# Kernel optimization log

Hardware: AMD Instinct MI355X
Metric: run time of the kernel (lower is better)

Reference implementation:

```python
"""Hybrid decoder layer (Griffin-style parallel gated merge of two token mixers, wrapped in a Conformer macaron FFN pair).

Per layer (pre-RMSNorm, plain residual adds):
  x = x + 1/2 * SwiGLU_1(RMSNorm(x))
  x = x + Mixer(RMSNorm(x))
  x = x + 1/2 * SwiGLU_2(RMSNorm(x))
then a final RMSNorm.
Mixer: one combined input projection whose columns are partitioned into
  [attn q | attn k | attn v | mLSTM q | mLSTM k | mLSTM v | mLSTM o | mLSTM i | mLSTM f | gate A | gate B]
  branch A: causal sliding-window (128) grouped-query attention with rotary and learned per-head sinks, banded 128-blocks
  branch B: chunkwise-parallel mLSTM matrix memory (exp input gate, sigmoid forget gate, max stabiliser), causal short conv on q/k, per-head norm, output gate
  each branch projected to D_MODEL, merged by per-channel sigmoid gates, then one output projection.
Input x: (BATCH, SEQ, D_MODEL) float32. Output: (BATCH, SEQ, D_MODEL).
"""
import jax, jax.numpy as jnp
from jax import lax
import numpy as np

D_MODEL = 1024
BATCH = 4
SEQ = 8192
DEPTH = 1

ATT_HEADS = 16
ATT_KV_HEADS = 4
ATT_HEAD_DIM = 64
ATT_WINDOW = 128
ATT_BLOCK = 128
ROPE_THETA = 10000.0
MLSTM_HEADS = 4
MLSTM_V_DIM = D_MODEL // MLSTM_HEADS
MLSTM_QK_DIM = MLSTM_V_DIM // 2
MLSTM_CHUNK = 128
MLSTM_CONV = 4
D_FF = 2816
RMS_EPS = 1e-5

ATT_Q_W = ATT_HEADS * ATT_HEAD_DIM
ATT_KV_W = ATT_KV_HEADS * ATT_HEAD_DIM
ML_QK_W = MLSTM_HEADS * MLSTM_QK_DIM
ML_V_W = MLSTM_HEADS * MLSTM_V_DIM
SPLITS = (ATT_Q_W, ATT_KV_W, ATT_KV_W, ML_QK_W, ML_QK_W, ML_V_W, ML_V_W,
          MLSTM_HEADS, MLSTM_HEADS, D_MODEL, D_MODEL)
IN_PROJ_W = sum(SPLITS)


def rms_norm(x, g):
    xf = x.astype(jnp.float32)
    y = xf * lax.rsqrt(jnp.mean(xf * xf, axis=-1, keepdims=True) + RMS_EPS)
    return (y * g.astype(jnp.float32)).astype(x.dtype)


def swiglu(h, w_gate, w_up, w_down):
    return (jax.nn.silu(h @ w_gate) * (h @ w_up)) @ w_down


def rope(x):
    half = x.shape[-1] // 2
    pos = jnp.arange(x.shape[1], dtype=jnp.float32)
    inv_freq = ROPE_THETA ** (-jnp.arange(half, dtype=jnp.float32) / half)
    ang = pos[:, None] * inv_freq[None, :]
    cos = jnp.cos(ang)[None, :, None, :]
    sin = jnp.sin(ang)[None, :, None, :]
    xf = x.astype(jnp.float32)
    x1, x2 = xf[..., :half], xf[..., half:]
    return jnp.concatenate([x1 * cos - x2 * sin, x2 * cos + x1 * sin], axis=-1).astype(x.dtype)


def sliding_window_attention(q, k, v, sinks):
    B, S = q.shape[0], q.shape[1]
    nb = S // ATT_BLOCK
    G = ATT_HEADS // ATT_KV_HEADS
    qb = q.reshape(B, nb, ATT_BLOCK, ATT_KV_HEADS, G, ATT_HEAD_DIM)

    def with_prev(t):
        tb = t.reshape(B, nb, ATT_BLOCK, ATT_KV_HEADS, ATT_HEAD_DIM)
        prev = jnp.pad(tb[:, :-1], ((0, 0), (1, 0), (0, 0), (0, 0), (0, 0)))
        return jnp.concatenate([prev, tb], axis=2)

    kb, vb = with_prev(k), with_prev(v)
    scores = jnp.einsum('bnqhgd,bnkhd->bnhgqk', qb, kb,
                        preferred_element_type=jnp.float32) * (ATT_HEAD_DIM ** -0.5)
    qi = jnp.arange(ATT_BLOCK)[:, None]
    kj = jnp.arange(2 * ATT_BLOCK)[None, :]
    rel = qi + ATT_BLOCK - kj
    band = (rel >= 0) & (rel < ATT_WINDOW)
    key_pos = jnp.arange(nb)[:, None, None] * ATT_BLOCK + kj[None] - ATT_BLOCK
    mask = band[None] & (key_pos >= 0)
    scores = jnp.where(mask[None, :, None, None], scores, -jnp.inf)
    sink = sinks.astype(jnp.float32).reshape(ATT_KV_HEADS, G)[None, None, :, :, None, None]
    m = jnp.maximum(scores.max(axis=-1, keepdims=True), sink)
    p = jnp.exp(scores - m)
    denom = p.sum(axis=-1, keepdims=True) + jnp.exp(sink - m)
    p = (p / denom).astype(v.dtype)
    out = jnp.einsum('bnhgqk,bnkhd->bnqhgd', p, vb)
    return out.reshape(B, S, ATT_Q_W)


def causal_depthwise_conv(x, w, b):
    K, C = w.shape
    y = lax.conv_general_dilated(x, w[:, None, :].astype(x.dtype), window_strides=(1,),
                                 padding=[(K - 1, 0)],
                                 dimension_numbers=('NWC', 'WIO', 'NWC'),
                                 feature_group_count=C)
    return y + b


def mlstm_chunkwise(q, k, v, i_pre, f_pre):
    B, S, H, Dk = q.shape
    Dv = v.shape[-1]
    L = MLSTM_CHUNK
    nc = S // L
    f32 = jnp.float32

    def chunks(t):
        return jnp.moveaxis(t.astype(f32).reshape(B, nc, L, H, -1), 3, 1)

    qc = chunks(q)
    kc = chunks(k) * (Dk ** -0.5)
    vc = chunks(v)
    ig = jnp.moveaxis(i_pre.astype(f32).reshape(B, nc, L, H), 3, 1)
    logf = jax.nn.log_sigmoid(jnp.moveaxis(f_pre.astype(f32).reshape(B, nc, L, H), 3, 1))
    b = jnp.cumsum(logf, axis=-1)
    b_end = b[..., -1]

    w_end = b_end[..., None] - b + ig
    m_loc = w_end.max(axis=-1)
    a = jnp.exp(w_end - m_loc[..., None])
    dC = jnp.einsum('bhclv,bhcld->bhcvd', a[..., None] * vc, kc)
    dn = jnp.einsum('bhcl,bhcld->bhcd', a, kc)

    def step(carry, inp):
        C, n, m = carry
        dC_c, dn_c, m_loc_c, b_end_c = inp
        m_new = jnp.maximum(b_end_c + m, m_loc_c)
        s_old = jnp.exp(b_end_c + m - m_new)
        s_new = jnp.exp(m_loc_c - m_new)
        C_new = s_old[..., None, None] * C + s_new[..., None, None] * dC_c
        n_new = s_old[..., None] * n + s_new[..., None] * dn_c
        return (C_new, n_new, m_new), (C, n, m)

    init = (jnp.zeros((B, H, Dv, Dk), f32), jnp.zeros((B, H, Dk), f32), jnp.zeros((B, H), f32))
    xs = (jnp.moveaxis(dC, 2, 0), jnp.moveaxis(dn, 2, 0),
          jnp.moveaxis(m_loc, 2, 0), jnp.moveaxis(b_end, 2, 0))
    _, (C_prev, n_prev, m_prev) = lax.scan(step, init, xs)
    C_prev = jnp.moveaxis(C_prev, 0, 2)
    n_prev = jnp.moveaxis(n_prev, 0, 2)
    m_prev = jnp.moveaxis(m_prev, 0, 2)

    causal = jnp.tril(jnp.ones((L, L), dtype=bool))
    log_d = jnp.where(causal, b[..., :, None] - b[..., None, :] + ig[..., None, :], -jnp.inf)
    log_inter = b + m_prev[..., None]
    m_t = jnp.maximum(log_d.max(axis=-1), log_inter)
    s = jnp.einsum('bhcld,bhcsd->bhcls', qc, kc) * jnp.exp(log_d - m_t[..., None])
    inter = jnp.exp(log_inter - m_t)
    num = (jnp.einsum('bhcls,bhcsv->bhclv', s, vc)
           + inter[..., None] * jnp.einsum('bhcld,bhcvd->bhclv', qc, C_prev))
    den = s.sum(axis=-1) + inter * jnp.einsum('bhcld,bhcd->bhcl', qc, n_prev)
    h = num / jnp.maximum(jnp.abs(den), jnp.exp(-m_t))[..., None]
    return jnp.moveaxis(h, 1, 3).reshape(B, S, H * Dv).astype(q.dtype)


def hybrid_mixer(h, w_in, b_i, b_f, attn_sinks, conv_w, conv_b, head_norm,
                 w_att, w_mlstm, w_out):
    B, S, _ = h.shape
    z = h @ w_in
    idx = np.cumsum(SPLITS)[:-1].tolist()
    q_a, k_a, v_a, q_m, k_m, v_m, o_m, i_m, f_m, g_a, g_m = jnp.split(z, idx, axis=-1)

    q_a = rope(q_a.reshape(B, S, ATT_HEADS, ATT_HEAD_DIM))
    k_a = rope(k_a.reshape(B, S, ATT_KV_HEADS, ATT_HEAD_DIM))
    v_a = v_a.reshape(B, S, ATT_KV_HEADS, ATT_HEAD_DIM)
    y_a = sliding_window_attention(q_a, k_a, v_a, attn_sinks) @ w_att

    qk = jax.nn.silu(causal_depthwise_conv(jnp.concatenate([q_m, k_m], axis=-1), conv_w, conv_b))
    q_m, k_m = qk[..., :ML_QK_W], qk[..., ML_QK_W:]
    h_m = mlstm_chunkwise(q_m.reshape(B, S, MLSTM_HEADS, MLSTM_QK_DIM),
                          k_m.reshape(B, S, MLSTM_HEADS, MLSTM_QK_DIM),
                          v_m.reshape(B, S, MLSTM_HEADS, MLSTM_V_DIM),
                          i_m + b_i, f_m + b_f)
    h_m = rms_norm(h_m.reshape(B, S, MLSTM_HEADS, MLSTM_V_DIM),
                   head_norm.reshape(MLSTM_HEADS, MLSTM_V_DIM)).reshape(B, S, ML_V_W)
    y_m = (jax.nn.sigmoid(o_m) * h_m) @ w_mlstm

    y = jax.nn.sigmoid(g_a) * y_a + jax.nn.sigmoid(g_m) * y_m
    return y @ w_out


def setup_inputs(seed: int = 0) -> dict:
    key = jax.random.key(seed)
    ks = jax.random.split(key, 24)
    f32 = jnp.float32

    def nrm(k, shape, scale):
        return jax.random.normal(k, shape, f32) * scale

    def gain(k, shape):
        return 1.0 + 0.02 * jax.random.normal(k, shape, f32)

    L = DEPTH
    return {
        "x": jax.random.normal(ks[0], (BATCH, SEQ, D_MODEL), f32),
        "ffn1_norm": gain(ks[1], (L, D_MODEL)),
        "ffn1_w_gate": nrm(ks[2], (L, D_MODEL, D_FF), D_MODEL ** -0.5),
        "ffn1_w_up": nrm(ks[3], (L, D_MODEL, D_FF), D_MODEL ** -0.5),
        "ffn1_w_down": nrm(ks[4], (L, D_FF, D_MODEL), D_FF ** -0.5),
        "mix_norm": gain(ks[5], (L, D_MODEL)),
        "w_in": nrm(ks[6], (L, D_MODEL, IN_PROJ_W), D_MODEL ** -0.5),
        "b_i": nrm(ks[7], (L, MLSTM_HEADS), 0.1),
        "b_f": jnp.linspace(3.0, 6.0, MLSTM_HEADS, dtype=f32)[None, :] + nrm(ks[8], (L, MLSTM_HEADS), 0.1),
        "attn_sinks": nrm(ks[9], (L, ATT_HEADS), 1.0),
        "conv_w": nrm(ks[10], (L, MLSTM_CONV, 2 * ML_QK_W), MLSTM_CONV ** -0.5),
        "conv_b": nrm(ks[11], (L, 2 * ML_QK_W), 0.01),
        "head_norm": gain(ks[12], (L, ML_V_W)),
        "w_att": nrm(ks[13], (L, ATT_Q_W, D_MODEL), ATT_Q_W ** -0.5),
        "w_mlstm": nrm(ks[14], (L, ML_V_W, D_MODEL), ML_V_W ** -0.5),
        "w_out": nrm(ks[15], (L, D_MODEL, D_MODEL), D_MODEL ** -0.5),
        "ffn2_norm": gain(ks[16], (L, D_MODEL)),
        "ffn2_w_gate": nrm(ks[17], (L, D_MODEL, D_FF), D_MODEL ** -0.5),
        "ffn2_w_up": nrm(ks[18], (L, D_MODEL, D_FF), D_MODEL ** -0.5),
        "ffn2_w_down": nrm(ks[19], (L, D_FF, D_MODEL), D_FF ** -0.5),
        "final_norm": gain(ks[20], (D_MODEL,)),
    }


def reference(x, ffn1_norm, ffn1_w_gate, ffn1_w_up, ffn1_w_down, mix_norm, w_in, b_i, b_f,
              attn_sinks, conv_w, conv_b, head_norm, w_att, w_mlstm, w_out,
              ffn2_norm, ffn2_w_gate, ffn2_w_up, ffn2_w_down, final_norm):
    for l in range(DEPTH):
        x = x + 0.5 * swiglu(rms_norm(x, ffn1_norm[l]), ffn1_w_gate[l], ffn1_w_up[l], ffn1_w_down[l])
        x = x + hybrid_mixer(rms_norm(x, mix_norm[l]), w_in[l], b_i[l], b_f[l], attn_sinks[l],
                             conv_w[l], conv_b[l], head_norm[l], w_att[l], w_mlstm[l], w_out[l])
        x = x + 0.5 * swiglu(rms_norm(x, ffn2_norm[l]), ffn2_w_gate[l], ffn2_w_up[l], ffn2_w_down[l])
    return rms_norm(x, final_norm)
```

## Files before the change

kernel.hip:

```cpp
#include <hip/hip_runtime.h>
#include <hip/hip_cooperative_groups.h>
#include <cstdio>
#include <cstdint>
#include <cmath>
namespace cg = cooperative_groups;

#ifndef MK_PER_PHASE_LAUNCH
#define MK_PER_PHASE_LAUNCH 0
#endif

namespace pg8 {
#define PG8_LAS __attribute__((address_space(3)))
typedef unsigned short bf16_t;
typedef short bf16x8 __attribute__((ext_vector_type(8)));
typedef float f32x4 __attribute__((ext_vector_type(4)));
typedef unsigned u32x4 __attribute__((ext_vector_type(4)));
constexpr int BM = 256, BK = 64, HALF = 128, HTB = HALF * BK * 2, STAGE_BYTES = 8 * HTB, NXCD = 8, WGM = 8;

__host__ __device__ __forceinline__ int lds_byte(int r, int c) { const int st = (r >> 4) * 2 + (c >> 5), rr = r & 15, cc = c & 31, ob = rr * 64 + cc * 2; return st * 1024 + (ob ^ (((ob >> 9) & 1) << 5)); }
__host__ __device__ __forceinline__ void stage_rc(int b, int& R, int& C) { const int st = b / 1024, sb = b % 1024, swz = sb ^ (((sb >> 9) & 1) << 5); R = (st >> 1) * 16 + swz / 64; C = (st & 1) * 32 + (swz % 64) / 2; }
__host__ __device__ __forceinline__ int perm32(int rho) { const int n = rho >> 4, i = rho & 15; return 8 * (i >> 2) + 4 * n + (i & 3); }

struct Unit { int pm, pn, kind; };
struct Gemm { const bf16_t* A0; const bf16_t* A1; const bf16_t* B0; const bf16_t* B1; int lda, K; };
// ... 9 lines not shown
    }
};
struct PairOrder {
    StaticOrder so;
    __host__ __device__ bool next(int i, Unit& u) const { if (!so.next(i >> 1, u)) return false; u.kind = i & 1; return true; }
};

__device__ __forceinline__ unsigned cvt_pk_bf16(float lo, float hi) { unsigned r; asm volatile("v_cvt_pk_bf16_f32 %0, %1, %2" : "=v"(r) : "v"(lo), "v"(hi)); return r; }
__device__ __forceinline__ float bf_lo(unsigned w) { return __uint_as_float(w << 16); }
__device__ __forceinline__ float bf_hi(unsigned w) { return __uint_as_float(w & 0xffff0000u); }
__device__ __forceinline__ float sigmoid_den(float x) { return 1.0f + __expf(-x); }


struct EpiBf16 {
    bf16_t* O; int ldc;
    __device__ __forceinline__ bool operator()(f32x4 (&acc)[2][2][4][2], const Unit& u, int wr, int wc, int fr, int fq) const {
        const int row0 = u.pm * BM + wr * 64 + fr, col0 = u.pn * BM + wc * 32 + 8 * fq;
#pragma unroll
        for (int ai = 0; ai < 2; ++ai)
#pragma unroll
            for (int m = 0; m < 4; ++m) { bf16_t* rowp = O + (size_t)(row0 + ai * HALF + m * 16) * ldc + col0;
#pragma unroll
                for (int bj = 0; bj < 2; ++bj) { const f32x4 v0 = acc[ai][bj][m][0], v1 = acc[ai][bj][m][1];
                    u32x4 w; w.x = cvt_pk_bf16(v0[0], v0[1]); w.y = cvt_pk_bf16(v0[2], v0[3]); w.z = cvt_pk_bf16(v1[0], v1[1]); w.w = cvt_pk_bf16(v1[2], v1[3]);
                    *(u32x4*)(rowp + bj * HALF) = w; } }
        return true;
    }
};
struct EpiSwiGLU {
    bf16_t* O; int ldc;
    __device__ __forceinline__ bool operator()(f32x4 (&acc)[2][2][4][2], const Unit& u, int wr, int wc, int fr, int fq) const {
        const int row0 = u.pm * BM + wr * 64 + fr, col0 = u.pn * HALF + wc * 32 + 8 * fq;
#pragma unroll
        for (int ai = 0; ai < 2; ++ai)
#pragma unroll
            for (int m = 0; m < 4; ++m) { bf16_t* rowp = O + (size_t)(row0 + ai * HALF + m * 16) * ldc + col0;
                float r[8];
#pragma unroll
                for (int n = 0; n < 2; ++n)
#pragma unroll
                    for (int e = 0; e < 4; ++e) { const float g = acc[ai][0][m][n][e], up = acc[ai][1][m][n][e]; r[4 * n + e] = g * __builtin_amdgcn_rcpf(1.0f + __expf(-g)) * up; }
                u32x4 w; w.x = cvt_pk_bf16(r[0], r[1]); w.y = cvt_pk_bf16(r[2], r[3]); w.z = cvt_pk_bf16(r[4], r[5]); w.w = cvt_pk_bf16(r[6], r[7]);
                *(u32x4*)rowp = w; }
        return true;
    }
};
struct EpiResid {
    const float* base; float* out; int ldc; float alpha;
    __device__ __forceinline__ bool operator()(f32x4 (&acc)[2][2][4][2], const Unit& u, int wr, int wc, int fr, int fq) const {
        const int row0 = u.pm * BM + wr * 64 + fr, col0 = u.pn * BM + wc * 32 + 8 * fq;
#pragma unroll
        for (int ai = 0; ai < 2; ++ai)
#pragma unroll
            for (int m = 0; m < 4; ++m) { const size_t off = (size_t)(row0 + ai * HALF + m * 16) * ldc + col0;
#pragma unroll
                for (int bj = 0; bj < 2; ++bj)
#pragma unroll
                    for (int n = 0; n < 2; ++n) { const f32x4 b = *(const f32x4*)(base + off + bj * HALF + 4 * n); *(f32x4*)(out + off + bj * HALF + 4 * n) = b + acc[ai][bj][m][n] * alpha; } }
        return true;
    }
};
struct EpiZG {
    bf16_t* O; int ldc; u32x4* GR; u32x4* GS;
    __device__ __forceinline__ bool operator()(f32x4 (&acc)[2][2][4][2], const Unit& u, int wr, int wc, int fr, int fq) const {
        if (u.pn < 18) {
            const int row0 = u.pm * BM + wr * 64 + fr, col0 = u.pn * BM + wc * 32 + 8 * fq;
#pragma unroll
            for (int ai = 0; ai < 2; ++ai)
#pragma unroll
                for (int m = 0; m < 4; ++m) { bf16_t* rowp = O + (size_t)(row0 + ai * HALF + m * 16) * ldc + col0;
#pragma unroll
                    for (int bj = 0; bj < 2; ++bj) { const f32x4 v0 = acc[ai][bj][m][0], v1 = acc[ai][bj][m][1];
                        u32x4 w; w.x = cvt_pk_bf16(v0[0], v0[1]); w.y = cvt_pk_bf16(v0[2], v0[3]); w.z = cvt_pk_bf16(v1[0], v1[1]); w.w = cvt_pk_bf16(v1[2], v1[3]);
                        *(u32x4*)(rowp + bj * HALF) = w; } }
        } else {
            const int t = u.pn - 18; const size_t base = (size_t)(u.pm * 8 + t) * 8 * 512 + threadIdx.x;
#pragma unroll
            for (int ai = 0; ai < 2; ++ai)
#pragma unroll
                for (int m = 0; m < 4; ++m) { float rho[8], sm[8];
#pragma unroll
                    for (int n = 0; n < 2; ++n)
#pragma unroll
                        for (int e = 0; e < 4; ++e) { const float da = sigmoid_den(acc[ai][0][m][n][e]), dm = sigmoid_den(acc[ai][1][m][n][e]); const float s = __builtin_amdgcn_rcpf(dm); sm[4 * n + e] = s; rho[4 * n + e] = dm * __builtin_amdgcn_rcpf(da); }
                    u32x4 wr_, ws_; wr_.x = cvt_pk_bf16(rho[0], rho[1]); wr_.y = cvt_pk_bf16(rho[2], rho[3]); wr_.z = cvt_pk_bf16(rho[4], rho[5]); wr_.w = cvt_pk_bf16(rho[6], rho[7]);
                    ws_.x = cvt_pk_bf16(sm[0], sm[1]); ws_.y = cvt_pk_bf16(sm[2], sm[3]); ws_.z = cvt_pk_bf16(sm[4], sm[5]); ws_.w = cvt_pk_bf16(sm[6], sm[7]);
                    GR[base + (size_t)(ai * 4 + m) * 512] = wr_; GS[base + (size_t)(ai * 4 + m) * 512] = ws_; }
        }
        return true;
    }
};
struct EpiMix {
    bf16_t* Y; int ldy; const u32x4* GR; const u32x4* GS;
    __device__ __forceinline__ bool operator()(f32x4 (&acc)[2][2][4][2], const Unit& u, int wr, int wc, int fr, int fq) const {
        const int row0 = u.pm * BM + wr * 64 + fr, col0 = u.pn * BM + wc * 32 + 8 * fq;
        const u32x4* G = u.kind == 0 ? GR : GS;
#pragma unroll
        for (int ai = 0; ai < 2; ++ai)
#pragma unroll
            for (int m = 0; m < 4; ++m) { const size_t off = (size_t)(row0 + ai * HALF + m * 16) * ldy + col0;
#pragma unroll
                for (int bj = 0; bj < 2; ++bj) {
                    const u32x4 gv = G[(size_t)((u.pm * 8 + 2 * u.pn + bj) * 8 + ai * 4 + m) * 512 + threadIdx.x];
                    const float f[8] = {bf_lo(gv.x), bf_hi(gv.x), bf_lo(gv.y), bf_hi(gv.y), bf_lo(gv.z), bf_hi(gv.z), bf_lo(gv.w), bf_hi(gv.w)};
                    if (u.kind == 0) {
#pragma unroll
                        for (int n = 0; n < 2; ++n)
#pragma unroll
                            for (int e = 0; e < 4; ++e) acc[ai][bj][m][n][e] *= f[4 * n + e];
                    } else {
                        float r[8];
// ... 103 lines not shown
typedef unsigned short bf16;
typedef float f32x4 __attribute__((ext_vector_type(4)));
typedef unsigned u32x4 __attribute__((ext_vector_type(4)));
typedef unsigned u32x2 __attribute__((ext_vector_type(2)));
#define LAS __attribute__((address_space(3)))

constexpr int BATCH = 4, SEQ = 8192, T = BATCH * SEQ, D = 1024, FF = 2816, NGU = 2 * FF, ZP = 4608, ZN = 6656, INW = 6664;
constexpr int ZQA = 0, ZKA = 1024, ZVA = 1280, ZQM = 1536, ZKM = 2048, ZVM = 2560, ZOM = 3584, ZGA = 4608, ZGM = 5632;
constexpr float RMS_EPS = 1e-5f;
constexpr size_t MiB = (size_t)1 << 20;
constexpr size_t WS_WA = 0, WS_WP = 17 * MiB, WS_ROPE = 23 * MiB, WS_GATE = 25 * MiB, WS_MISC = 26 * MiB, WS_HA = 28 * MiB, WS_Z = 92 * MiB, WS_GR = 380 * MiB, WS_GS = 444 * MiB, WS_END = 508 * MiB;
constexpr size_t WA_GU = 0, WA_DN = 11 * MiB;
constexpr int LDS_BYTES = 147456;
constexpr int NPHASE = 14;

struct Args {
    const float* in[21]; float* out; unsigned char* ws; float inv_freq[32]; int ph_lo, ph_hi;
};

__device__ __forceinline__ unsigned f2bf(float f) { unsigned u = __builtin_bit_cast(unsigned, f); return (u + 0x7fffu + ((u >> 16) & 1u)) >> 16; }
typedef float f32x2_t __attribute__((ext_vector_type(2)));
typedef __bf16 bf16x2_t __attribute__((ext_vector_type(2)));
__device__ __forceinline__ unsigned pk2(float lo, float hi) { return __builtin_bit_cast(unsigned, __builtin_convertvector((f32x2_t){lo, hi}, bf16x2_t)); }
__device__ __forceinline__ float bf2f(bf16 b) { return __uint_as_float((unsigned)b << 16); }
__device__ __forceinline__ float wave_sum(float v) {
#pragma unroll
    for (int o = 1; o < 64; o <<= 1) v += __shfl_xor(v, o);
    return v;
}

__device__ __forceinline__ void transpose_item(const float* W, int pitch, int src_col0, int K, bf16* WT, int dst_row0, int k0, LAS float* scr, int lane) {
    typedef float f32x2v __attribute__((ext_vector_type(2)));
#pragma unroll 8
    for (int i = 0; i < 32; ++i) { const int kk = 2 * i + (lane >> 5), cc = 2 * (lane & 31); const f32x2v v = *(const f32x2v*)(W + (size_t)(k0 + kk) * pitch + src_col0 + cc); scr[kk * 65 + cc] = v.x; scr[kk * 65 + cc + 1] = v.y; }
    asm volatile("s_waitcnt lgkmcnt(0)" ::: "memory");
    const int c = lane & 7;
#pragma unroll
    for (int j = 0; j < 8; ++j) { const int n = (lane >> 3) + 8 * j; const LAS float* s = scr + (8 * c) * 65 + n;
        u32x4 o; o.x = pk2(s[0 * 65], s[1 * 65]); o.y = pk2(s[2 * 65], s[3 * 65]); o.z = pk2(s[4 * 65], s[5 * 65]); o.w = pk2(s[6 * 65], s[7 * 65]);
        *(u32x4*)(WT + (size_t)(dst_row0 + n) * K + k0 + 8 * c) = o; }
    asm volatile("s_waitcnt lgkmcnt(0)" ::: "memory");
}
__device__ __forceinline__ void convert_weight(const float* W, int pitch, int K, int nblk, bf16* WT, int mode, int gw, int NGW, LAS float* scr, int lane) {
    const int nitems = (K / 64) * nblk;
    for (int it = gw; it < nitems; it += NGW) {
        const int kb = it / nblk, nb = it % nblk; int src = 64 * nb, dst = 64 * nb;
        if (mode == 1) dst = 256 * (src >> 7) + (src & 127);
        else if (mode == 2) dst = 256 * (src >> 7) + (src & 127) + 128;
        else if (mode == 3) { if (dst >= 4608) { const int rel = dst - 4608, t = rel >> 8, w = rel & 255; src = 4616 + ((w & 128) ? 1024 : 0) + 128 * t + (w & 127); } }
        transpose_item(W, pitch, src, K, WT, dst, 64 * kb, scr, lane);
    }
}

__device__ __forceinline__ void norm_row(const float* xrow, const float* gain, bf16* orow, int lane, f32x4 (&v)[4]) {
    const f32x4* xr = (const f32x4*)xrow + lane; const f32x4* gr = (const f32x4*)gain + lane;
    float s = 0.f;
#pragma unroll
    for (int j = 0; j < 4; ++j) { v[j] = xr[64 * j]; s += (v[j].x * v[j].x + v[j].y * v[j].y) + (v[j].z * v[j].z + v[j].w * v[j].w); }
    const float rstd = 1.0f / sqrtf(wave_sum(s) * (1.0f / D) + RMS_EPS);
    unsigned long long* o8 = (unsigned long long*)orow + lane;
#pragma unroll
    for (int j = 0; j < 4; ++j) { const f32x4 g = gr[64 * j]; v[j] = v[j] * rstd * g;
        o8[64 * j] = (unsigned long long)pk2(v[j].x, v[j].y) | ((unsigned long long)pk2(v[j].z, v[j].w) << 32); }
}

namespace mm {
typedef short bf16x8 __attribute__((ext_vector_type(8)));
typedef short s16x4 __attribute__((ext_vector_type(4)));
typedef short v4i16_t __attribute__((ext_vector_type(4)));
typedef float f32x16 __attribute__((ext_vector_type(16)));
typedef float f32x8 __attribute__((ext_vector_type(8)));
typedef __bf16 bfv8 __attribute__((ext_vector_type(8)));
#define MFMA32(a, b, c) __builtin_amdgcn_mfma_f32_32x32x16_bf16((a), (b), (c), 0, 0, 0)
constexpr int PQ = 272, PV = 528;
__device__ __forceinline__ s16x4 vtr(const LAS unsigned char* p) { return __builtin_bit_cast(s16x4, __builtin_amdgcn_ds_read_tr16_b64_v4i16((LAS v4i16_t*)p)); }
__device__ __forceinline__ bf16x8 rowread(const LAS unsigned char* img, int pitch, int r0, int k0, int lane) { return *(const LAS bf16x8*)(img + (r0 + (lane & 31)) * pitch + (k0 + 8 * (lane >> 5)) * 2); }
template <bool PERM> __device__ __forceinline__ bf16x8 trread(const LAS unsigned char* img, int pitch, int k0, int c0, int lane) {
    const int h = lane >> 5, blk = (lane >> 4) & 1, q = (lane & 15) >> 2, p = lane & 3;
    const int rlo = PERM ? k0 + 4 * h + q : k0 + 8 * h + q, rhi = PERM ? k0 + 8 + 4 * h + q : k0 + 8 * h + 4 + q;
    const int cb = (c0 + 16 * blk + 4 * p) * 2;
    const s16x4 lo = vtr(img + rlo * pitch + cb), hi = vtr(img + rhi * pitch + cb);
    return __builtin_shufflevector(lo, hi, 0, 1, 2, 3, 4, 5, 6, 7);
}
__device__ __forceinline__ bf16x8 pack8(const f32x16& x, int s) {
    f32x8 v;
#pragma unroll
    for (int j = 0; j < 8; ++j) v[j] = x[8 * s + j];
    return __builtin_bit_cast(bf16x8, __builtin_convertvector(v, bfv8));
}
__device__ __forceinline__ void stage_conv(LAS unsigned char* img, const bf16* z, size_t tokb, int t0, int zcol0, const float* cw, const float* cbias, float scale, int tid) {
    const int cg8 = (tid & 15) * 8, lr = tid >> 4;
    float w[4][8], bb[8];
#pragma unroll
    for (int j = 0; j < 4; ++j) { const f32x4 a = *(const f32x4*)(cw + j * 1024 + cg8), b = *(const f32x4*)(cw + j * 1024 + cg8 + 4); w[j][0] = a.x; w[j][1] = a.y; w[j][2] = a.z; w[j][3] = a.w; w[j][4] = b.x; w[j][5] = b.y; w[j][6] = b.z; w[j][7] = b.w; }
    { const f32x4 a = *(const f32x4*)(cbias + cg8), b = *(const f32x4*)(cbias + cg8 + 4); bb[0] = a.x; bb[1] = a.y; bb[2] = a.z; bb[3] = a.w; bb[4] = b.x; bb[5] = b.y; bb[6] = b.z; bb[7] = b.w; }
    float r[7][8];
#pragma unroll
    for (int jj = 0; jj < 7; ++jj) { const int t = t0 + 4 * lr - 3 + jj; u32x4 v = {0u, 0u, 0u, 0u};
        if (t >= 0) v = *(const u32x4*)(z + (tokb + t) * ZP + zcol0 + cg8);
        r[jj][0] = pg8::bf_lo(v.x); r[jj][1] = pg8::bf_hi(v.x); r[jj][2] = pg8::bf_lo(v.y); r[jj][3] = pg8::bf_hi(v.y); r[jj][4] = pg8::bf_lo(v.z); r[jj][5] = pg8::bf_hi(v.z); r[jj][6] = pg8::bf_lo(v.w); r[jj][7] = pg8::bf_hi(v.w); }
#pragma unroll
    for (int i = 0; i < 4; ++i) { float y[8];
#pragma unroll
        for (int e = 0; e < 8; ++e) { float s = w[0][e] * r[i][e] + w[1][e] * r[i + 1][e] + w[2][e] * r[i + 2][e] + w[3][e] * r[i + 3][e] + bb[e]; y[e] = s * __builtin_amdgcn_rcpf(1.0f + __expf(-s)) * scale; }
        u32x4 o; o.x = pk2(y[0], y[1]); o.y = pk2(y[2], y[3]); o.z = pk2(y[4], y[5]); o.w = pk2(y[6], y[7]);
        *(LAS u32x4*)(img + (4 * lr + i) * PQ + cg8 * 2) = o; }
}
template <bool SCALE> __device__ __forceinline__ void stage_v(LAS unsigned char* img, const bf16* z, size_t tok0, int h, const LAS float* aa, int tid) {
    const int v8 = (tid & 31) * 8, l0 = tid >> 5;
#pragma unroll
    for (int i = 0; i < 8; ++i) { const int l = l0 + 16 * i; u32x4 v = *(const u32x4*)(z + (tok0 + l) * ZP + ZVM + h * 256 + v8);
// ... 167 lines not shown
#pragma unroll
            for (int st = 0; st < 4; ++st) S[st] = MFMA32(akc[st], bqc, S[st]);
            __builtin_amdgcn_sched_barrier(0);
            bqc = bqn;
#pragma unroll
            for (int st = 0; st < 4; ++st) akc[st] = akn[st];
        }
    }
    float dsum = 0.f;
#pragma unroll
    for (int st = 0; st < 4; ++st) {
#pragma unroll
        for (int g = 0; g < 4; ++g) { const int s0 = 32 * st + 8 * g + 4 * hh; const f32x4 u4 = *(const LAS f32x4*)(uu + s0);
#pragma unroll
            for (int e = 0; e < 4; ++e) { const float w = (s0 + e <= l) ? __expf(e0 + u4[e]) : 0.f; const float v = S[st][4 * g + e] * w; S[st][4 * g + e] = v; dsum += v; } } }
    dsum += __shfl_xor(dsum, 32);
    bf16x8 fr[4][2];
#pragma unroll
    for (int st = 0; st < 4; ++st) { fr[st][0] = pack8(S[st], 0); fr[st][1] = pack8(S[st], 1); }
    float qn = 0.f;
#pragma unroll
    for (int d8 = 0; d8 < 8; ++d8) { const bf16x8 qf = *(const LAS bf16x8*)(qimg + l * PQ + (64 * hh + 8 * d8) * 2); const f32x4 na = *(const LAS f32x4*)(np + 64 * hh + 8 * d8), nb = *(const LAS f32x4*)(np + 64 * hh + 8 * d8 + 4);
        qn += bf2f((bf16)qf[0]) * na.x + bf2f((bf16)qf[1]) * na.y + bf2f((bf16)qf[2]) * na.z + bf2f((bf16)qf[3]) * na.w + bf2f((bf16)qf[4]) * nb.x + bf2f((bf16)qf[5]) * nb.y + bf2f((bf16)qf[6]) * nb.z + bf2f((bf16)qf[7]) * nb.w; }
    qn += __shfl_xor(qn, 32);
    const float den = dsum + inter * qn, rden = 1.0f / fmaxf(fabsf(den), __expf(-mt));
    {
        bf16x8 avc[4];
#pragma unroll
        for (int vt = 0; vt < 4; ++vt) avc[vt] = trread<true>(vimg, PV, 0, 128 * vw + 32 * vt, lane);
#pragma unroll
        for (int step = 0; step < 8; ++step) {
            bf16x8 avn[4] = {avc[0], avc[1], avc[2], avc[3]};
            if (step < 7) {
#pragma unroll
                for (int vt = 0; vt < 4; ++vt) avn[vt] = trread<true>(vimg, PV, 16 * (step + 1), 128 * vw + 32 * vt, lane); }
            __builtin_amdgcn_sched_barrier(0);
#pragma unroll
            for (int vt = 0; vt < 4; ++vt) O[vt] = MFMA32(avc[vt], fr[step >> 1][step & 1], O[vt]);
            __builtin_amdgcn_sched_barrier(0);
#pragma unroll
            for (int vt = 0; vt < 4; ++vt) avc[vt] = avn[vt];
        }
    }
    bf16* orow = z + (tok0 + l) * ZP + ZOM + h * 256;
    float ss = 0.f;
#pragma unroll
    for (int vt = 0; vt < 4; ++vt)
#pragma unroll
        for (int i = 0; i < 16; ++i) { const float v = O[vt][i] * rden; O[vt][i] = v; ss += v * v; }
    ss += __shfl_xor(ss, 32);
    if (hh == 0) part[vw * 128 + l] = ss;
    __syncthreads();
    const float rstd = 1.0f / sqrtf((part[l] + part[128 + l]) * (1.0f / 256.0f) + RMS_EPS);
#pragma unroll
    for (int vt = 0; vt < 4; ++vt)
#pragma unroll
        for (int g = 0; g < 4; ++g) { const int v0 = 128 * vw + 32 * vt + 8 * g + 4 * hh; const u32x2 ow = *(const u32x2*)(orow + v0); const f32x4 gn = *(const f32x4*)(hn + h * 256 + v0);
            const float r0 = O[vt][4 * g] * rstd * gn.x * __builtin_amdgcn_rcpf(1.0f + __expf(-pg8::bf_lo(ow.x))), r1 = O[vt][4 * g + 1] * rstd * gn.y * __builtin_amdgcn_rcpf(1.0f + __expf(-pg8::bf_hi(ow.x)));
            const float r2 = O[vt][4 * g + 2] * rstd * gn.z * __builtin_amdgcn_rcpf(1.0f + __expf(-pg8::bf_lo(ow.y))), r3 = O[vt][4 * g + 3] * rstd * gn.w * __builtin_amdgcn_rcpf(1.0f + __expf(-pg8::bf_hi(ow.y)));
            u32x2 o; o.x = pk2(r0, r1); o.y = pk2(r2, r3); *(u32x2*)(orow + v0) = o; }
}
}


namespace at {
using namespace mm;
constexpr int PK = 144;
constexpr int OFF_K = 0, OFF_V = 256 * PK;
__device__ __forceinline__ void unpack8(const u32x4 v, float (&x)[8]) { x[0] = pg8::bf_lo(v.x); x[1] = pg8::bf_hi(v.x); x[2] = pg8::bf_lo(v.y); x[3] = pg8::bf_hi(v.y); x[4] = pg8::bf_lo(v.z); x[5] = pg8::bf_hi(v.z); x[6] = pg8::bf_lo(v.w); x[7] = pg8::bf_hi(v.w); }
__device__ __forceinline__ void load8f(const float* p, float (&x)[8]) { const f32x4 a = *(const f32x4*)p, b = *(const f32x4*)(p + 4); x[0] = a.x; x[1] = a.y; x[2] = a.z; x[3] = a.w; x[4] = b.x; x[5] = b.y; x[6] = b.z; x[7] = b.w; }
__device__ __forceinline__ bf16x8 cvt8(const float (&y)[8]) { f32x8 v;
#pragma unroll
    for (int e = 0; e < 8; ++e) v[e] = y[e];
    return __builtin_bit_cast(bf16x8, __builtin_convertvector(v, bfv8)); }
__device__ __forceinline__ void attn_item(bf16* z, const float* rope_cos, const float* rope_sin, const float* sinks, int item, LAS unsigned char* L, int tid, int lane, int wave) {
    const int hk = item & 3, n = (item >> 2) & 63, b = item >> 8;
    const size_t tok0 = (size_t)b * SEQ + (size_t)n * 128;
    LAS unsigned char* kimg = L + OFF_K; LAS unsigned char* vimg = L + OFF_V;
    __syncthreads();
    for (int idx = tid; idx < 1024; idx += 512) {
        const int key = idx >> 2, c8 = (idx & 3) * 8;
        bf16x8 o1 = {0, 0, 0, 0, 0, 0, 0, 0}, o2 = {0, 0, 0, 0, 0, 0, 0, 0};
        if (n > 0 || key >= 128) {
            const bf16* zr = z + (tok0 + key - 128) * ZP + ZKA + hk * 64;
            float x1[8], x2[8], cs[8], sn[8], y1[8], y2[8];
            unpack8(*(const u32x4*)(zr + c8), x1); unpack8(*(const u32x4*)(zr + c8 + 32), x2);
            const int pos = n * 128 + key - 128;
            load8f(rope_cos + pos * 32 + c8, cs); load8f(rope_sin + pos * 32 + c8, sn);
#pragma unroll
            for (int e = 0; e < 8; ++e) { y1[e] = x1[e] * cs[e] - x2[e] * sn[e]; y2[e] = x2[e] * cs[e] + x1[e] * sn[e]; }
            o1 = cvt8(y1); o2 = cvt8(y2);
        }
        *(LAS bf16x8*)(kimg + key * PK + c8 * 2) = o1; *(LAS bf16x8*)(kimg + key * PK + (c8 + 32) * 2) = o2;
    }
    for (int idx = tid; idx < 2048; idx += 512) {
        const int key = idx >> 3, c8 = (idx & 7) * 8; u32x4 v = {0u, 0u, 0u, 0u};
        if (n > 0 || key >= 128) v = *(const u32x4*)(z + (tok0 + key - 128) * ZP + ZVA + hk * 64 + c8);
        *(LAS u32x4*)(vimg + key * PK + c8 * 2) = v;
    }
    __syncthreads();
    const int r = lane & 31, hh = lane >> 5;
#pragma unroll 1
    for (int gsel = 0; gsel < 2; ++gsel) {
        const int gi = wave + 8 * gsel, g = gi >> 2, j = gi & 3, head = hk * 4 + g;
        bf16* qrow = z + (tok0 + 32 * j + r) * ZP + ZQA + head * 64; const int pos = n * 128 + 32 * j + r;
        u32x4 raw[4];
#pragma unroll
        for (int ks = 0; ks < 4; ++ks) raw[ks] = *(const u32x4*)(qrow + 16 * ks + 8 * hh);
        bf16x8 qf[4];
#pragma unroll
// ... 69 lines not shown
    unsigned sum, cnt, mine, sp = 0u;
    for (;;) {
        sum = 0u; cnt = 0u; mine = 0u;
#pragma unroll
        for (unsigned j = 0; j < 16; ++j) { const unsigned c = xb_ld(&bar[XB_XCNT(j)]); sum += c; cnt += (c > 0u) ? 1u : 0u; mine = (j == x) ? c : mine; }
        if (sum == G) break;
        __builtin_amdgcn_s_sleep(1);
        if ((++sp & 255u) == 0u) { if (xb_ld(&bar[XB_TMO])) break; if (sp > XB_SPIN_CAP) { atomicAdd(&bar[XB_TMO], 1u); break; } }
    }
    nloc = mine > 0u ? mine : 1u; nx = cnt > 0u ? cnt : 1u;
}
__device__ __forceinline__ void xcd_barrier(const XcdBarrier& b) {
    asm volatile("s_waitcnt vmcnt(0)" ::: "memory");
    __syncthreads();
    if (threadIdx.x == 0) {
        unsigned* bar = b.bar;
        __builtin_amdgcn_s_waitcnt(0);
        unsigned nloc = b.st[0], nx = b.st[1];
        if (nloc == 0u) { xcd_barrier_complete(bar, b.x, nloc, nx); b.st[0] = nloc; b.st[1] = nx; }
        const unsigned old = xb_add(&bar[XB_XSUB(b.x)], 1u);
        const unsigned gen = old / nloc;
        if (old + 1u == (gen + 1u) * nloc) {
            __builtin_amdgcn_fence(__ATOMIC_RELEASE, "agent");
            asm volatile("s_waitcnt vmcnt(0)" ::: "memory");
            const unsigned og = xb_add(&bar[XB_TOP], 1u);
            const unsigned tg = og / nx;
            if (og + 1u == (tg + 1u) * nx) xb_add(&bar[XB_TOPGEN], 1u);
            else XB_SPIN(xb_ld(&bar[XB_TOPGEN]) == tg, bar);
            __builtin_amdgcn_fence(__ATOMIC_ACQUIRE, "agent");
            xb_add(&bar[XB_XGEN(b.x)], 1u);
            asm volatile("s_waitcnt vmcnt(0)" ::: "memory");
        } else {
            XB_SPIN(xb_ld(&bar[XB_XGEN(b.x)]) == gen, bar);
            __builtin_amdgcn_fence(__ATOMIC_ACQUIRE, "agent");
            asm volatile("s_waitcnt vmcnt(0)" ::: "memory");
        }
    }
    __syncthreads();
}

__global__ void __launch_bounds__(512, 2) mega_fwd(Args args) {
    extern __shared__ __attribute__((aligned(16))) unsigned char lds[];
    cg::grid_group grid = cg::this_grid();
    const int tid = threadIdx.x, lane = tid & 63, wave = __builtin_amdgcn_readfirstlane(tid >> 6);
    const int G = gridDim.x, gw = blockIdx.x * 8 + wave, NGW = G * 8;
    unsigned char* ws = args.ws;
    const float* x = args.in[0];
    float* out = args.out;
    bf16* WA = (bf16*)(ws + WS_WA); bf16* Wgu = (bf16*)(ws + WS_WA + WA_GU); bf16* Wdn = (bf16*)(ws + WS_WA + WA_DN);
    bf16* Watt = (bf16*)(ws + WS_WP); bf16* Wml = (bf16*)(ws + WS_WP + 2 * MiB); bf16* Wout = (bf16*)(ws + WS_WP + 4 * MiB);
    float* rope_cos = (float*)(ws + WS_ROPE); float* rope_sin = rope_cos + SEQ * 32;
    float* gates = (float*)(ws + WS_GATE);
    float* dnb = (float*)(ws + WS_MISC); float* mlocb = dnb + 1024 * 128; float* bendb = mlocb + 1024; float* mprevb = bendb + 1024;
    bf16* hA = (bf16*)(ws + WS_HA); bf16* Z = (bf16*)(ws + WS_Z); bf16* HID = (bf16*)(ws + WS_Z);
    LAS float* scr = (LAS float*)((LAS unsigned char*)lds + wave * 16640);
    const int lo = args.ph_lo, hi = args.ph_hi;
#define IN(k) (lo <= (k) && (k) < hi)
    unsigned* barw = (unsigned*)(ws + WS_MISC + MiB);
    volatile LAS unsigned* bst = (volatile LAS unsigned*)((LAS unsigned char*)lds + LDS_BYTES - 16);
    if (lo == 0) {
        if (blockIdx.x == 0) for (int u = tid; u < XCD_BAR_WORDS; u += 512) barw[u] = 0u;
        if (tid < 2) bst[tid] = 0u;
    }
    XcdBarrier xbar; xbar.bar = barw; xbar.x = 0; xbar.st = bst;
#define SEAM(k) do { if (IN(k) && IN((k) + 1)) { if ((k) == 0) { grid.sync(); xbar = xcd_barrier_post(barw, bst); } else xcd_barrier(xbar); } } while (0)

    if (IN(0)) {
        convert_weight(args.in[2], FF, D, FF / 64, Wgu, 1, gw, NGW, scr, lane);
        convert_weight(args.in[3], FF, D, FF / 64, Wgu, 2, gw, NGW, scr, lane);
        convert_weight(args.in[4], D, FF, D / 64, Wdn, 0, gw, NGW, scr, lane);
        convert_weight(args.in[13], D, D, D / 64, Watt, 0, gw, NGW, scr, lane);
        convert_weight(args.in[14], D, D, D / 64, Wml, 0, gw, NGW, scr, lane);
        convert_weight(args.in[15], D, D, D / 64, Wout, 0, gw, NGW, scr, lane);
        for (int idx = blockIdx.x * 512 + tid; idx < SEQ * 32; idx += G * 512) {
            const int pos = idx >> 5, i = idx & 31;
            const float angf = (float)pos * args.inv_freq[i];
            const double ang = (double)angf;
            const double kq = rint(ang * 0.63661977236758134308);
            const double y = (ang - kq * 1.57079632679489655800) - kq * 6.123233995736766e-17;
            const double y2 = y * y;
            const double sy = y * (1.0 + y2 * (-1.0 / 6 + y2 * (1.0 / 120 + y2 * (-1.0 / 5040 + y2 * (1.0 / 362880 + y2 * (-1.0 / 39916800 + y2 * (1.0 / 6227020800.0)))))));
            const double cy = 1.0 + y2 * (-0.5 + y2 * (1.0 / 24 + y2 * (-1.0 / 720 + y2 * (1.0 / 40320 + y2 * (-1.0 / 3628800 + y2 * (1.0 / 479001600.0 + y2 * (-1.0 / 87178291200.0)))))));
            const long long qi = (long long)kq; const int qd = (int)(qi & 3);
            const double sn = qd == 0 ? sy : qd == 1 ? cy : qd == 2 ? -sy : -cy;
            const double cs = qd == 0 ? cy : qd == 1 ? -sy : qd == 2 ? -cy : sy;
            rope_cos[idx] = (float)cs; rope_sin[idx] = (float)sn;
        }
        for (int r = gw; r < T; r += NGW) { f32x4 v[4]; norm_row(x + (size_t)r * D, args.in[1], hA + (size_t)r * D, lane, v); }
    }
    SEAM(0);
    if (IN(1)) {
        pg8::Gemm g{hA, hA, Wgu, Wgu, D, D}; pg8::StaticOrder S; S.init(T, NGU, G, (int)blockIdx.x);
        pg8::EpiSwiGLU E{HID, FF};
        pg8::gemm_phase<pg8::EpiSwiGLU, pg8::StaticOrder>((PG8_LAS unsigned char*)lds, g, S, E);
    }
    SEAM(1);
    if (IN(2)) {
        pg8::Gemm g{HID, HID, Wdn, Wdn, FF, FF}; pg8::StaticOrder S; S.init(T, D, G, (int)blockIdx.x);
        pg8::EpiResid E{x, out, D, 0.5f};
        pg8::gemm_phase<pg8::EpiResid, pg8::StaticOrder>((PG8_LAS unsigned char*)lds, g, S, E);
    }
    SEAM(2);
    if (IN(3)) {
        convert_weight(args.in[6], INW, D, ZN / 64, WA, 3, gw, NGW, scr, lane);
        const float* win = args.in[6];
        f32x4 wga[16], wgb[16];
#pragma unroll
// ... 2 lines not shown
            for (int e = 0; e < 4; ++e) { const int k = 256 * j + 4 * lane + e; wga[4 * j + e] = *(const f32x4*)(win + (size_t)k * INW + 4608); wgb[4 * j + e] = *(const f32x4*)(win + (size_t)k * INW + 4612); }
        for (int r = gw; r < T; r += NGW) {
            f32x4 v[4]; norm_row(out + (size_t)r * D, args.in[5], hA + (size_t)r * D, lane, v);
            float gsum[8];
#pragma unroll
            for (int e = 0; e < 8; ++e) gsum[e] = 0.f;
#pragma unroll
            for (int j = 0; j < 4; ++j)
#pragma unroll
                for (int e = 0; e < 4; ++e) { const f32x4 wa = wga[4 * j + e], wb = wgb[4 * j + e]; const float hv = v[j][e];
                    gsum[0] += hv * wa.x; gsum[1] += hv * wa.y; gsum[2] += hv * wa.z; gsum[3] += hv * wa.w; gsum[4] += hv * wb.x; gsum[5] += hv * wb.y; gsum[6] += hv * wb.z; gsum[7] += hv * wb.w; }
#pragma unroll
            for (int e = 0; e < 8; ++e) gsum[e] = wave_sum(gsum[e]);
            if (lane < 8) {
                float val = lane == 0 ? gsum[0] : lane == 1 ? gsum[1] : lane == 2 ? gsum[2] : lane == 3 ? gsum[3] : lane == 4 ? gsum[4] : lane == 5 ? gsum[5] : lane == 6 ? gsum[6] : gsum[7];
                if (lane < 4) val += args.in[7][lane];
                else { const float xx = val + args.in[8][lane - 4]; val = fminf(xx, 0.f) - log1pf(expf(-fabsf(xx))); }
                gates[(size_t)r * 8 + lane] = val;
            }
        }
    }
    SEAM(3);
    if (IN(4)) {
        pg8::Gemm g{hA, hA, WA, WA, D, D}; pg8::StaticOrder S; S.init(T, ZN, G, (int)blockIdx.x);
        pg8::EpiZG E{Z, ZP, (pg8::u32x4*)(ws + WS_GR), (pg8::u32x4*)(ws + WS_GS)};
        pg8::gemm_phase<pg8::EpiZG, pg8::StaticOrder>((PG8_LAS unsigned char*)lds, g, S, E);
    }
    SEAM(4);
    if (IN(5)) {
        for (int it = blockIdx.x; it < 1024; it += G) if ((it & 63) != 63) mm::dc_item(Z, gates, args.in[10], args.in[11], hA, dnb, mlocb, bendb, it, (LAS unsigned char*)lds, tid, lane, wave);
        for (int it = blockIdx.x; it < 1024; it += G) at::attn_item(Z, rope_cos, rope_sin, args.in[9], it, (LAS unsigned char*)lds, tid, lane, wave);
    }
    SEAM(5);
    if (IN(6)) {
        __syncthreads();
        mm::scan_phase(hA, dnb, mlocb, bendb, mprevb, G, tid);
        convert_weight(args.in[17], FF, D, FF / 64, Wgu, 1, gw, NGW, scr, lane);
        convert_weight(args.in[18], FF, D, FF / 64, Wgu, 2, gw, NGW, scr, lane);
        convert_weight(args.in[19], D, FF, D / 64, Wdn, 0, gw, NGW, scr, lane);
    }
    SEAM(6);
    if (IN(7)) {
        for (int it = blockIdx.x; it < 1024; it += G) mm::out_item(Z, gates, args.in[10], args.in[11], hA, dnb, mprevb, args.in[12], it, (LAS unsigned char*)lds, tid, lane, wave);
    }
    SEAM(7);
    if (IN(8)) {
        pg8::Gemm g{Z + ZQA, Z + ZOM, Watt, Wml, ZP, D}; pg8::PairOrder S; S.so.init(T, D, G, (int)blockIdx.x);
        pg8::EpiMix E{Z + ZQM, ZP, (const pg8::u32x4*)(ws + WS_GR), (const pg8::u32x4*)(ws + WS_GS)};
        pg8::gemm_phase<pg8::EpiMix, pg8::PairOrder>((PG8_LAS unsigned char*)lds, g, S, E);
    }
    SEAM(8);
    if (IN(9)) {
        pg8::Gemm g{Z + ZQM, Z + ZQM, Wout, Wout, ZP, D}; pg8::StaticOrder S; S.init(T, D, G, (int)blockIdx.x);
        pg8::EpiResid E{out, out, D, 1.0f};
        pg8::gemm_phase<pg8::EpiResid, pg8::StaticOrder>((PG8_LAS unsigned char*)lds, g, S, E);
    }
    SEAM(9);
    if (IN(10)) {
        for (int r = gw; r < T; r += NGW) { f32x4 v[4]; norm_row(out + (size_t)r * D, args.in[16], hA + (size_t)r * D, lane, v); }
    }
    SEAM(10);
    if (IN(11)) {
        pg8::Gemm g{hA, hA, Wgu, Wgu, D, D}; pg8::StaticOrder S; S.init(T, NGU, G, (int)blockIdx.x);
        pg8::EpiSwiGLU E{HID, FF};
        pg8::gemm_phase<pg8::EpiSwiGLU, pg8::StaticOrder>((PG8_LAS unsigned char*)lds, g, S, E);
    }
    SEAM(11);
    if (IN(12)) {
        pg8::Gemm g{HID, HID, Wdn, Wdn, FF, FF}; pg8::StaticOrder S; S.init(T, D, G, (int)blockIdx.x);
        pg8::EpiResid E{out, out, D, 0.5f};
        pg8::gemm_phase<pg8::EpiResid, pg8::StaticOrder>((PG8_LAS unsigned char*)lds, g, S, E);
    }
    SEAM(12);
    if (IN(13)) {
        const float* gain = args.in[20];
        for (int r = gw; r < T; r += NGW) {
            f32x4* xr = (f32x4*)(out + (size_t)r * D) + lane; const f32x4* gr = (const f32x4*)gain + lane;
            f32x4 v[4]; float s = 0.f;
#pragma unroll
            for (int j = 0; j < 4; ++j) { v[j] = xr[64 * j]; s += (v[j].x * v[j].x + v[j].y * v[j].y) + (v[j].z * v[j].z + v[j].w * v[j].w); }
            const float rstd = 1.0f / sqrtf(wave_sum(s) * (1.0f / D) + RMS_EPS);
#pragma unroll
            for (int j = 0; j < 4; ++j) xr[64 * j] = v[j] * rstd * gr[64 * j];
        }
    }
#undef IN
#undef SEAM
}

extern "C" void kernel_launch(void* const* d_in, const int* in_sizes, int n_in, void* d_out, int out_size, void* d_ws, size_t ws_size, hipStream_t stream) {
    static int grid = 0;
    if (grid == 0) {
        if (n_in != 21 || out_size != T * D || ws_size < WS_END) { fprintf(stderr, "kernel_launch: unexpected shapes (n_in %d out %d ws %zu)\n", n_in, out_size, ws_size); grid = -1; return; }
        int dev = 0, cus = 0, per_cu = 0;
        hipGetDevice(&dev); hipDeviceGetAttribute(&cus, hipDeviceAttributeMultiprocessorCount, dev);
        if (hipFuncSetAttribute((const void*)mega_fwd, hipFuncAttributeMaxDynamicSharedMemorySize, LDS_BYTES) != hipSuccess) { fprintf(stderr, "kernel_launch: hipFuncSetAttribute failed\n"); grid = -1; return; }
        if (hipOccupancyMaxActiveBlocksPerMultiprocessor(&per_cu, (const void*)mega_fwd, 512, LDS_BYTES) != hipSuccess || per_cu < 1) { fprintf(stderr, "kernel_launch: occupancy query failed (%d)\n", per_cu); per_cu = 1; }
        (void)hipGetLastError();
        grid = cus * per_cu;
    }
    if (grid < 0) return;
    Args a{};
    for (int i = 0; i < 21; ++i) a.in[i] = (const float*)d_in[i];
    a.out = (float*)d_out; a.ws = (unsigned char*)d_ws;
    for (int i = 0; i < 32; ++i) a.inv_freq[i] = (float)pow(10000.0, -(double)i / 32.0);
#if MK_PER_PHASE_LAUNCH
    for (int ph = 0; ph < NPHASE; ++ph) { a.ph_lo = ph; a.ph_hi = ph + 1; hipLaunchKernelGGL(mega_fwd, dim3(grid), dim3(512), LDS_BYTES, stream, a); }
#else
    a.ph_lo = 0; a.ph_hi = NPHASE;
    void* kargs[] = {&a};
    hipError_t e = hipLaunchCooperativeKernel((const void*)mega_fwd, dim3(grid), dim3(512), kargs, LDS_BYTES, stream);
    if (e != hipSuccess) fprintf(stderr, "kernel_launch: cooperative launch failed: %s (grid %d)\n", hipGetErrorString(e), grid);
#endif
}
```

Measured before the change: 2.210 ms.

## Keep mixer and FFN2 residual deltas in a bf16 buffer, fold into norms

The output-projection GEMM now writes its result as a bf16 delta buffer instead of read-modify-writing the fp32 residual stream. The FFN2 down-projection accumulates into that same bf16 buffer. The following RMSNorm and the final norm add the delta back into x. This removes the fp32 read and write traffic from two GEMM epilogues. Load batching with sched barriers is also added to the residual epilogue and the mLSTM output-gate loop. In exchange, the mixer and FFN2 contributions are rounded to bf16 before they are summed, which may cost accuracy, and the delta buffer reuses the WS_GR workspace region.

```diff
diff --git a/kernel.hip b/kernel.hip
--- a/kernel.hip
+++ b/kernel.hip
@@ -85,11 +85,47 @@
 #pragma unroll
         for (int ai = 0; ai < 2; ++ai)
 #pragma unroll
-            for (int m = 0; m < 4; ++m) { const size_t off = (size_t)(row0 + ai * HALF + m * 16) * ldc + col0;
-#pragma unroll
-                for (int bj = 0; bj < 2; ++bj)
-#pragma unroll
-                    for (int n = 0; n < 2; ++n) { const f32x4 b = *(const f32x4*)(base + off + bj * HALF + 4 * n); *(f32x4*)(out + off + bj * HALF + 4 * n) = b + acc[ai][bj][m][n] * alpha; } }
+            for (int mh = 0; mh < 2; ++mh) {
+                f32x4 bv[2][2][2];
+#pragma unroll
+                for (int m2 = 0; m2 < 2; ++m2) { const size_t off = (size_t)(row0 + ai * HALF + (2 * mh + m2) * 16) * ldc + col0;
+#pragma unroll
+                    for (int bj = 0; bj < 2; ++bj)
+#pragma unroll
+                        for (int n = 0; n < 2; ++n) bv[m2][bj][n] = *(const f32x4*)(base + off + bj * HALF + 4 * n); }
+                __builtin_amdgcn_sched_barrier(0);
+#pragma unroll
+                for (int m2 = 0; m2 < 2; ++m2) { const int m = 2 * mh + m2; const size_t off = (size_t)(row0 + ai * HALF + m * 16) * ldc + col0;
+#pragma unroll
+                    for (int bj = 0; bj < 2; ++bj)
+#pragma unroll
+                        for (int n = 0; n < 2; ++n) *(f32x4*)(out + off + bj * HALF + 4 * n) = bv[m2][bj][n] + acc[ai][bj][m][n] * alpha; }
+                __builtin_amdgcn_sched_barrier(0);
+            }
+        return true;
+    }
+};
+struct EpiAccBf16 {
+    bf16_t* Dl; int ldc; float alpha;
+    __device__ __forceinline__ bool operator()(f32x4 (&acc)[2][2][4][2], const Unit& u, int wr, int wc, int fr, int fq) const {
+        const int row0 = u.pm * BM + wr * 64 + fr, col0 = u.pn * BM + wc * 32 + 8 * fq;
+#pragma unroll
+        for (int ai = 0; ai < 2; ++ai) {
+            u32x4 dv[4][2];
+#pragma unroll
+            for (int m = 0; m < 4; ++m)
+#pragma unroll
+                for (int bj = 0; bj < 2; ++bj) dv[m][bj] = *(const u32x4*)(Dl + (size_t)(row0 + ai * HALF + m * 16) * ldc + col0 + bj * HALF);
+            __builtin_amdgcn_sched_barrier(0);
+#pragma unroll
+            for (int m = 0; m < 4; ++m)
+#pragma unroll
+                for (int bj = 0; bj < 2; ++bj) { const u32x4 d4 = dv[m][bj]; const f32x4 v0 = acc[ai][bj][m][0] * alpha, v1 = acc[ai][bj][m][1] * alpha;
+                    u32x4 w; w.x = cvt_pk_bf16(bf_lo(d4.x) + v0[0], bf_hi(d4.x) + v0[1]); w.y = cvt_pk_bf16(bf_lo(d4.y) + v0[2], bf_hi(d4.y) + v0[3]);
+                    w.z = cvt_pk_bf16(bf_lo(d4.z) + v1[0], bf_hi(d4.z) + v1[1]); w.w = cvt_pk_bf16(bf_lo(d4.w) + v1[2], bf_hi(d4.w) + v1[3]);
+                    *(u32x4*)(Dl + (size_t)(row0 + ai * HALF + m * 16) * ldc + col0 + bj * HALF) = w; }
+            __builtin_amdgcn_sched_barrier(0);
+        }
         return true;
     }
 };
@@ -299,11 +335,15 @@
     }
 }
 
-__device__ __forceinline__ void norm_row(const float* xrow, const float* gain, bf16* orow, int lane, f32x4 (&v)[4]) {
+__device__ __forceinline__ void norm_row(const float* xrow, const float* gain, bf16* orow, int lane, f32x4 (&v)[4], const bf16* drow = nullptr) {
     const f32x4* xr = (const f32x4*)xrow + lane; const f32x4* gr = (const f32x4*)gain + lane;
     float s = 0.f;
-#pragma unroll
-    for (int j = 0; j < 4; ++j) { v[j] = xr[64 * j]; s += (v[j].x * v[j].x + v[j].y * v[j].y) + (v[j].z * v[j].z + v[j].w * v[j].w); }
+    u32x2 dd[4] = {{0u, 0u}, {0u, 0u}, {0u, 0u}, {0u, 0u}};
+    if (drow) {
+#pragma unroll
+        for (int j = 0; j < 4; ++j) dd[j] = ((const u32x2*)drow)[64 * j + lane]; }
+#pragma unroll
+    for (int j = 0; j < 4; ++j) { v[j] = xr[64 * j]; if (drow) { v[j].x += pg8::bf_lo(dd[j].x); v[j].y += pg8::bf_hi(dd[j].x); v[j].z += pg8::bf_lo(dd[j].y); v[j].w += pg8::bf_hi(dd[j].y); } s += (v[j].x * v[j].x + v[j].y * v[j].y) + (v[j].z * v[j].z + v[j].w * v[j].w); }
     const float rstd = 1.0f / sqrtf(wave_sum(s) * (1.0f / D) + RMS_EPS);
     unsigned long long* o8 = (unsigned long long*)orow + lane;
 #pragma unroll
@@ -577,10 +617,16 @@
     if (hh == 0) part[vw * 128 + l] = ss;
     __syncthreads();
     const float rstd = 1.0f / sqrtf((part[l] + part[128 + l]) * (1.0f / 256.0f) + RMS_EPS);
+    u32x2 owp[4][4];
 #pragma unroll
     for (int vt = 0; vt < 4; ++vt)
 #pragma unroll
-        for (int g = 0; g < 4; ++g) { const int v0 = 128 * vw + 32 * vt + 8 * g + 4 * hh; const u32x2 ow = *(const u32x2*)(orow + v0); const f32x4 gn = *(const f32x4*)(hn + h * 256 + v0);
+        for (int g = 0; g < 4; ++g) owp[vt][g] = *(const u32x2*)(orow + 128 * vw + 32 * vt + 8 * g + 4 * hh);
+    __builtin_amdgcn_sched_barrier(0);
+#pragma unroll
+    for (int vt = 0; vt < 4; ++vt)
+#pragma unroll
+        for (int g = 0; g < 4; ++g) { const int v0 = 128 * vw + 32 * vt + 8 * g + 4 * hh; const u32x2 ow = owp[vt][g]; const f32x4 gn = *(const f32x4*)(hn + h * 256 + v0);
             const float r0 = O[vt][4 * g] * rstd * gn.x * __builtin_amdgcn_rcpf(1.0f + __expf(-pg8::bf_lo(ow.x))), r1 = O[vt][4 * g + 1] * rstd * gn.y * __builtin_amdgcn_rcpf(1.0f + __expf(-pg8::bf_hi(ow.x)));
             const float r2 = O[vt][4 * g + 2] * rstd * gn.z * __builtin_amdgcn_rcpf(1.0f + __expf(-pg8::bf_lo(ow.y))), r3 = O[vt][4 * g + 3] * rstd * gn.w * __builtin_amdgcn_rcpf(1.0f + __expf(-pg8::bf_hi(ow.y)));
             u32x2 o; o.x = pk2(r0, r1); o.y = pk2(r2, r3); *(u32x2*)(orow + v0) = o; }
@@ -756,7 +802,7 @@
     float* rope_cos = (float*)(ws + WS_ROPE); float* rope_sin = rope_cos + SEQ * 32;
     float* gates = (float*)(ws + WS_GATE);
     float* dnb = (float*)(ws + WS_MISC); float* mlocb = dnb + 1024 * 128; float* bendb = mlocb + 1024; float* mprevb = bendb + 1024;
-    bf16* hA = (bf16*)(ws + WS_HA); bf16* Z = (bf16*)(ws + WS_Z); bf16* HID = (bf16*)(ws + WS_Z);
+    bf16* hA = (bf16*)(ws + WS_HA); bf16* Z = (bf16*)(ws + WS_Z); bf16* HID = (bf16*)(ws + WS_Z); bf16* DL = (bf16*)(ws + WS_GR);
     LAS float* scr = (LAS float*)((LAS unsigned char*)lds + wave * 16640);
     const int lo = args.ph_lo, hi = args.ph_hi;
 #define IN(k) (lo <= (k) && (k) < hi)
@@ -865,12 +911,12 @@
     SEAM(8);
     if (IN(9)) {
         pg8::Gemm g{Z + ZQM, Z + ZQM, Wout, Wout, ZP, D}; pg8::StaticOrder S; S.init(T, D, G, (int)blockIdx.x);
-        pg8::EpiResid E{out, out, D, 1.0f};
-        pg8::gemm_phase<pg8::EpiResid, pg8::StaticOrder>((PG8_LAS unsigned char*)lds, g, S, E);
+        pg8::EpiBf16 E{DL, D};
+        pg8::gemm_phase<pg8::EpiBf16, pg8::StaticOrder>((PG8_LAS unsigned char*)lds, g, S, E);
     }
     SEAM(9);
     if (IN(10)) {
-        for (int r = gw; r < T; r += NGW) { f32x4 v[4]; norm_row(out + (size_t)r * D, args.in[16], hA + (size_t)r * D, lane, v); }
+        for (int r = gw; r < T; r += NGW) { f32x4 v[4]; norm_row(out + (size_t)r * D, args.in[16], hA + (size_t)r * D, lane, v, DL + (size_t)r * D); }
     }
     SEAM(10);
     if (IN(11)) {
@@ -881,8 +927,8 @@
     SEAM(11);
     if (IN(12)) {
         pg8::Gemm g{HID, HID, Wdn, Wdn, FF, FF}; pg8::StaticOrder S; S.init(T, D, G, (int)blockIdx.x);
-        pg8::EpiResid E{out, out, D, 0.5f};
-        pg8::gemm_phase<pg8::EpiResid, pg8::StaticOrder>((PG8_LAS unsigned char*)lds, g, S, E);
+        pg8::EpiAccBf16 E{DL, D, 0.5f};
+        pg8::gemm_phase<pg8::EpiAccBf16, pg8::StaticOrder>((PG8_LAS unsigned char*)lds, g, S, E);
     }
     SEAM(12);
     if (IN(13)) {
@@ -891,7 +937,8 @@
             f32x4* xr = (f32x4*)(out + (size_t)r * D) + lane; const f32x4* gr = (const f32x4*)gain + lane;
             f32x4 v[4]; float s = 0.f;
 #pragma unroll
-            for (int j = 0; j < 4; ++j) { v[j] = xr[64 * j]; s += (v[j].x * v[j].x + v[j].y * v[j].y) + (v[j].z * v[j].z + v[j].w * v[j].w); }
+            for (int j = 0; j < 4; ++j) { v[j] = xr[64 * j]; const u32x2 dd = ((const u32x2*)(DL + (size_t)r * D))[64 * j + lane]; v[j].x += pg8::bf_lo(dd.x); v[j].y += pg8::bf_hi(dd.x); v[j].z += pg8::bf_lo(dd.y); v[j].w += pg8::bf_hi(dd.y);
+                s += (v[j].x * v[j].x + v[j].y * v[j].y) + (v[j].z * v[j].z + v[j].w * v[j].w); }
             const float rstd = 1.0f / sqrtf(wave_sum(s) * (1.0f / D) + RMS_EPS);
 #pragma unroll
             for (int j = 0; j < 4; ++j) xr[64 * j] = v[j] * rstd * gr[64 * j];
```

After: 2.199 ms (median of 2 runs). No clear change (-0.5%).
